# Performance work log

Hardware: AMD Instinct MI355X
Metric: run time of the kernel (lower is better)

The kernel has to match this reference:

```python
import jax, jax.numpy as jnp
from jax import lax
import numpy as np

D_MODEL = 1024
BATCH = 8
SEQ = 4096
DEPTH = 2

CHUNK = 64
NORM_EPS = 1e-5

RWKV_HEAD_DIM = 64
RWKV_WIDTH = D_MODEL
RWKV_HEADS = RWKV_WIDTH // RWKV_HEAD_DIM
RWKV_DECAY_RANK = 64
RWKV_ICL_RANK = 64
RWKV_GATE_RANK = 160
RWKV_GN_EPS = 64e-5

HGRN_HEAD_DIM = 128
HGRN_WIDTH = D_MODEL
HGRN_HEADS = HGRN_WIDTH // HGRN_HEAD_DIM

SSM_WIDTH = 2 * D_MODEL
SSM_HEAD_DIM = 64
SSM_HEADS = SSM_WIDTH // SSM_HEAD_DIM
SSM_GROUPS = 4
SSM_HEADS_PER_GROUP = SSM_HEADS // SSM_GROUPS
SSM_STATE = 128
SSM_CONV_WIDTH = 4
SSM_CONV_DIM = SSM_WIDTH + 2 * SSM_GROUPS * SSM_STATE

N_BRANCHES = 3
FFN_HIDDEN = ((8 * D_MODEL + 3 * 256 - 1) // (3 * 256)) * 256

RWKV_COLS = 3 * RWKV_WIDTH + RWKV_DECAY_RANK + RWKV_ICL_RANK + RWKV_GATE_RANK
HGRN_COLS = 4 * HGRN_WIDTH
SSM_COLS = SSM_WIDTH + SSM_CONV_DIM + SSM_HEADS
GATE_COLS = N_BRANCHES * D_MODEL
OFF_HGRN = RWKV_COLS
OFF_SSM = OFF_HGRN + HGRN_COLS
OFF_GATE = OFF_SSM + SSM_COLS
IN_COLS = OFF_GATE + GATE_COLS


def rmsnorm(x, gain):
    xf = x.astype(jnp.float32)
    y = xf * lax.rsqrt(jnp.mean(xf * xf, axis=-1, keepdims=True) + NORM_EPS)
    return (y * gain.astype(jnp.float32)).astype(x.dtype)


def to_chunks(t):
    b, s = t.shape[:2]
    return jnp.swapaxes(t.reshape(b, s // CHUNK, CHUNK, *t.shape[2:]), 0, 1)


def from_chunks(t):
    n, b = t.shape[:2]
    return jnp.swapaxes(t, 0, 1).reshape(b, n * CHUNK, *t.shape[3:])


def causal_mask():
    return jnp.tril(jnp.ones((CHUNK, CHUNK), dtype=bool))


def rwkv7_mixer(u, mu, w0, w_up, a0, a_up, g_up, k_k, k_a, r_k, gn_w, gn_b):
    b, s, _ = u.shape
    f32 = jnp.float32
    hd = (RWKV_HEADS, RWKV_HEAD_DIM)
    u_prev = jnp.pad(u, ((0, 0), (1, 0), (0, 0)))[:, :-1]
    u = u + (u_prev - u) * mu
    bounds = np.cumsum([RWKV_WIDTH, RWKV_WIDTH, RWKV_WIDTH, RWKV_DECAY_RANK, RWKV_ICL_RANK]).tolist()
    r, k, v, xw, xa, xg = jnp.split(u, bounds, axis=-1)
    log_w = -jnp.exp(-jax.nn.softplus(-(w0 + jnp.tanh(xw) @ w_up)) - 0.5)
    a = jax.nn.sigmoid(a0 + xa @ a_up)
    g = jax.nn.sigmoid(xg) @ g_up
    heads = lambda t: t.astype(f32).reshape(b, s, *hd)
    r, k, v, a, log_w = heads(r), heads(k), heads(v), heads(a), heads(log_w)
    kk = k * k_k.astype(f32).reshape(hd)
    kk = kk / jnp.maximum(jnp.sqrt(jnp.sum(kk * kk, axis=-1, keepdims=True)), 1e-12)
    k = k * (1.0 + (a - 1.0) * k_a.astype(f32).reshape(hd))

    def step(state, inp):
        r_t, w_t, k_t, v_t, ka_t, kb_t = inp
        sa = jnp.einsum('bhvk,bhk->bhv', state, ka_t)
        state = (state * w_t[:, :, None, :] + sa[..., None] * kb_t[:, :, None, :]
                 + v_t[..., None] * k_t[:, :, None, :])
        return state, jnp.einsum('bhvk,bhk->bhv', state, r_t)

    xs = tuple(jnp.moveaxis(t, 1, 0) for t in (r, jnp.exp(log_w), k, v, -kk, kk * a))
    state0 = jnp.zeros((b, RWKV_HEADS, RWKV_HEAD_DIM, RWKV_HEAD_DIM), f32)
    _, o = lax.scan(step, state0, xs)
    o = jnp.moveaxis(o, 0, 1)
    mean = jnp.mean(o, axis=-1, keepdims=True)
    var = jnp.mean(jnp.square(o - mean), axis=-1, keepdims=True)
    o = (o - mean) * lax.rsqrt(var + RWKV_GN_EPS) * gn_w.astype(f32).reshape(hd) + gn_b.astype(f32).reshape(hd)
    o = o + jnp.sum(r * k * r_k.astype(f32), axis=-1, keepdims=True) * v
    return o.reshape(b, s, RWKV_WIDTH).astype(u.dtype) * g


def hgrn2_mixer(u, lb, gn_w):
    b, s, _ = u.shape
    f32 = jnp.float32
    hd = (HGRN_HEADS, HGRN_HEAD_DIM)
    q, f_pre, i, g = jnp.split(u, 4, axis=-1)
    heads = lambda t: t.astype(f32).reshape(b, s, *hd)
    lb = lb.astype(f32).reshape(hd)
    log_f = jnp.logaddexp(jnp.log(lb), jnp.log1p(-lb) + jax.nn.log_sigmoid(heads(f_pre)))
    k = -jnp.expm1(log_f)
    q = jax.nn.silu(heads(q))
    v = heads(i)
    mask = causal_mask()[None, :, :, None, None]

    def step(state, inp):
        q_c, k_c, v_c, lf_c = inp
        cum = jnp.cumsum(lf_c, axis=1)
        decay = jnp.exp(jnp.where(mask, cum[:, :, None] - cum[:, None, :], -jnp.inf))
        scores = jnp.einsum('bthd,btshd,bshd->bths', q_c, decay, k_c)
        o = (jnp.einsum('bths,bshv->bthv', scores, v_c)
             + jnp.einsum('bthd,bhdv->bthv', q_c * jnp.exp(cum), state))
        last = cum[:, -1]
        state = (jnp.exp(last)[..., None] * state
                 + jnp.einsum('bshd,bshv->bhdv', k_c * jnp.exp(last[:, None] - cum), v_c))
        return state, o

    state0 = jnp.zeros((b, HGRN_HEADS, HGRN_HEAD_DIM, HGRN_HEAD_DIM), f32)
    _, o = lax.scan(step, state0, tuple(to_chunks(t) for t in (q, k, v, log_f)))
    o = from_chunks(o)
    o = o * lax.rsqrt(jnp.mean(o * o, axis=-1, keepdims=True) + NORM_EPS) * gn_w.astype(f32).reshape(hd)
    return o.reshape(b, s, HGRN_WIDTH).astype(u.dtype) * jax.nn.sigmoid(g)


def mamba2_mixer(u, conv_w, conv_b, dt_bias, a_log, d_skip, gn_w):
    b, s, _ = u.shape
    f32 = jnp.float32
    gh = (SSM_GROUPS, SSM_HEADS_PER_GROUP)
    z, xbc, dt = jnp.split(u, [SSM_WIDTH, SSM_WIDTH + SSM_CONV_DIM], axis=-1)
    xpad = jnp.pad(xbc, ((0, 0), (SSM_CONV_WIDTH - 1, 0), (0, 0)))
    conv = conv_b + sum(xpad[:, j:j + s] * conv_w[:, j] for j in range(SSM_CONV_WIDTH))
    xbc = jax.nn.silu(conv)
    x, bm, cm = jnp.split(xbc, [SSM_WIDTH, SSM_WIDTH + SSM_GROUPS * SSM_STATE], axis=-1)
    x = x.astype(f32).reshape(b, s, *gh, SSM_HEAD_DIM)
    bm = bm.astype(f32).reshape(b, s, SSM_GROUPS, SSM_STATE)
    cm = cm.astype(f32).reshape(b, s, SSM_GROUPS, SSM_STATE)
    dt = jax.nn.softplus(dt.astype(f32) + dt_bias.astype(f32)).reshape(b, s, *gh)
    log_a = dt * (-jnp.exp(a_log.astype(f32))).reshape(gh)
    mask = causal_mask()[None, :, :, None, None]

    def step(state, inp):
        x_c, b_c, c_c, dt_c, la_c = inp
        cum = jnp.cumsum(la_c, axis=1)
        decay = jnp.exp(jnp.where(mask, cum[:, :, None] - cum[:, None, :], -jnp.inf))
        cb = jnp.einsum('btgn,bsgn->btsg', c_c, b_c)
        y = jnp.einsum('btsg,btsgh,bsgh,bsghp->btghp', cb, decay, dt_c, x_c)
        y = y + jnp.einsum('btgn,bghpn->btghp', c_c, state) * jnp.exp(cum)[..., None]
        last = cum[:, -1]
        w_s = jnp.exp(last[:, None] - cum) * dt_c
        state = (jnp.exp(last)[..., None, None] * state
                 + jnp.einsum('bsgn,bsgh,bsghp->bghpn', b_c, w_s, x_c))
        return state, y

    state0 = jnp.zeros((b, *gh, SSM_HEAD_DIM, SSM_STATE), f32)
    _, y = lax.scan(step, state0, tuple(to_chunks(t) for t in (x, bm, cm, dt, log_a)))
    y = from_chunks(y) + d_skip.astype(f32).reshape(*gh, 1) * x
    y = y.reshape(b, s, SSM_WIDTH) * jax.nn.silu(z.astype(f32))
    y = y.reshape(b, s, SSM_GROUPS, SSM_WIDTH // SSM_GROUPS)
    y = y * lax.rsqrt(jnp.mean(y * y, axis=-1, keepdims=True) + NORM_EPS)
    return (y.reshape(b, s, SSM_WIDTH) * gn_w.astype(f32)).astype(u.dtype)


def setup_inputs(seed: int = 0) -> dict:
    key = jax.random.key(seed)
    ks = iter(jax.random.split(key, 40))
    L, D = DEPTH, D_MODEL
    nrm = lambda shape, scale: scale * jax.random.normal(next(ks), shape, jnp.float32)
    unif = lambda shape, lo, hi: jax.random.uniform(next(ks), shape, jnp.float32, lo, hi)
    x = nrm((BATCH, SEQ, D), 1.0)
    norm_mix = 1.0 + nrm((L, D), 0.02)
    w_in = nrm((L, D, IN_COLS), D ** -0.5)
    rwkv_mu = unif((L, RWKV_COLS), 0.0, 1.0)
    rwkv_w0 = unif((L, RWKV_WIDTH), -4.0, 0.0)
    rwkv_w_up = nrm((L, RWKV_DECAY_RANK, RWKV_WIDTH), 0.5 * RWKV_DECAY_RANK ** -0.5)
    rwkv_a0 = nrm((L, RWKV_WIDTH), 0.5)
    rwkv_a_up = nrm((L, RWKV_ICL_RANK, RWKV_WIDTH), 0.5 * RWKV_ICL_RANK ** -0.5)
    rwkv_g_up = nrm((L, RWKV_GATE_RANK, RWKV_WIDTH), RWKV_GATE_RANK ** -0.5)
    rwkv_k_k = 0.85 + nrm((L, RWKV_WIDTH), 0.02)
    rwkv_k_a = 1.0 + nrm((L, RWKV_WIDTH), 0.02)
    rwkv_r_k = nrm((L, RWKV_HEADS, RWKV_HEAD_DIM), 0.1)
    rwkv_gn_w = 1.0 + nrm((L, RWKV_WIDTH), 0.02)
    rwkv_gn_b = nrm((L, RWKV_WIDTH), 0.02)
    hgrn_lb_logits = nrm((L, HGRN_WIDTH), 0.5)
    hgrn_gn_w = 1.0 + nrm((L, HGRN_WIDTH), 0.02)
    ssm_conv_w = nrm((L, SSM_CONV_DIM, SSM_CONV_WIDTH), SSM_CONV_WIDTH ** -0.5)
    ssm_conv_b = nrm((L, SSM_CONV_DIM), 0.02)
    dt0 = jnp.exp(unif((L, SSM_HEADS), float(np.log(1e-3)), float(np.log(1e-1))))
    ssm_dt_bias = dt0 + jnp.log(-jnp.expm1(-dt0))
    ssm_a_log = jnp.log(unif((L, SSM_HEADS), 1.0, 16.0))
    ssm_d = 1.0 + nrm((L, SSM_HEADS), 0.1)
    ssm_gn_w = 1.0 + nrm((L, SSM_WIDTH), 0.02)
    w_branch = jnp.concatenate([nrm((L, RWKV_WIDTH, D), RWKV_WIDTH ** -0.5),
                                nrm((L, HGRN_WIDTH, D), HGRN_WIDTH ** -0.5),
                                nrm((L, SSM_WIDTH, D), SSM_WIDTH ** -0.5)], axis=1)
    w_out = nrm((L, D, D), D ** -0.5)
    norm_ffn = 1.0 + nrm((L, D), 0.02)
    w_ffn_in = nrm((L, D, 2 * FFN_HIDDEN), D ** -0.5)
    w_ffn_out = nrm((L, FFN_HIDDEN, D), FFN_HIDDEN ** -0.5)
    norm_final = 1.0 + nrm((D,), 0.02)
    return {'x': x, 'norm_mix': norm_mix, 'w_in': w_in,
            'rwkv_mu': rwkv_mu, 'rwkv_w0': rwkv_w0, 'rwkv_w_up': rwkv_w_up, 'rwkv_a0': rwkv_a0,
            'rwkv_a_up': rwkv_a_up, 'rwkv_g_up': rwkv_g_up, 'rwkv_k_k': rwkv_k_k, 'rwkv_k_a': rwkv_k_a,
            'rwkv_r_k': rwkv_r_k, 'rwkv_gn_w': rwkv_gn_w, 'rwkv_gn_b': rwkv_gn_b,
            'hgrn_lb_logits': hgrn_lb_logits, 'hgrn_gn_w': hgrn_gn_w,
            'ssm_conv_w': ssm_conv_w, 'ssm_conv_b': ssm_conv_b, 'ssm_dt_bias': ssm_dt_bias,
            'ssm_a_log': ssm_a_log, 'ssm_d': ssm_d, 'ssm_gn_w': ssm_gn_w,
            'w_branch': w_branch, 'w_out': w_out, 'norm_ffn': norm_ffn,
            'w_ffn_in': w_ffn_in, 'w_ffn_out': w_ffn_out, 'norm_final': norm_final}

# ... rest of the reference not shown
```

## Files before the change

kernel.hip:

```cpp
#include <hip/hip_runtime.h>
#include <hip/hip_cooperative_groups.h>
#include <stdint.h>
#include <stdio.h>
namespace cg = cooperative_groups;

typedef unsigned short u16;
using bf16x8 = __attribute__((ext_vector_type(8))) short;
using f32x4  = __attribute__((ext_vector_type(4))) float;
using u32x4 = __attribute__((ext_vector_type(4))) unsigned int;
using u32x2 = __attribute__((ext_vector_type(2))) unsigned int;

#define DM 1024
#define SEQ 4096
#define TTOK 32768
#define SL 512
#define NSEG 8
#define RS 4096
#define NTHR 256
#ifndef SCANPROBE
#define SCANPROBE 0
#endif

constexpr size_t al(size_t x) { return (x + 255) & ~(size_t)255; }
constexpr size_t WIN = 0;
// ... 376 lines not shown
  u16* pka = (u16*)(p->ws + O_PKA); u16* pkb = (u16*)(p->ws + O_PKB); float* bonus = (float*)(p->ws + O_BONUS);
  const float* mu = p->in[3] + layer * 3360; const float* kk_ = p->in[9] + layer * 1024; const float* ka_ = p->in[10] + layer * 1024;
  const float* rk_ = p->in[11] + layer * 1024;
  {
    u16* sxbc = (u16*)(p->ws + O_SXBC);
    const int gt = bid * NTHR + tidx(), gs = nb * NTHR;
    for (int idx = gt; idx < 8 * 3 * 3072; idx += gs) { int b = idx / 9216, c = idx - b * 9216; sxbc[(size_t)(b * 515) * 3072 + c] = sxbc[(size_t)(b * 515 + 512) * 3072 + c]; }
  }
  const int lane = tidx() & 63, wv = tidx() >> 6;
#pragma unroll 1
  for (int task = bid * 4 + wv; task < RS * 4; task += nb * 4) {
    const int r = task >> 2, col = (task & 3) * 256 + lane * 4;
    const size_t ro = (size_t)((r >> 9) * 513 + 1 + (r & 511)) * 3456 + col;
    f32x4 rc = cvt4(*(const u32x2*)(urw + ro)), rp = cvt4(*(const u32x2*)(urw + ro - 3456));
    f32x4 kc = cvt4(*(const u32x2*)(urw + ro + 1024)), kp = cvt4(*(const u32x2*)(urw + ro - 3456 + 1024));
    f32x4 vc = cvt4(*(const u32x2*)(urw + ro + 2048)), vp = cvt4(*(const u32x2*)(urw + ro - 3456 + 2048));
    f32x4 a = cvt4(*(const u32x2*)(rwa + (size_t)r * 1024 + col));
    f32x4 rr = rc + (rp - rc) * *(const f32x4*)(mu + col);
    f32x4 k = kc + (kp - kc) * *(const f32x4*)(mu + 1024 + col);
    f32x4 vv = vc + (vp - vc) * *(const f32x4*)(mu + 2048 + col);
    f32x4 kkv = k * *(const f32x4*)(kk_ + col);
    float n2 = red16(kkv[0] * kkv[0] + kkv[1] * kkv[1] + kkv[2] * kkv[2] + kkv[3] * kkv[3]);
    const float inv = 1.f / fmaxf(sqrtf(n2), 1e-12f);
    f32x4 kkn = kkv * inv;
    f32x4 kmod = k * (1.f + (a - 1.f) * *(const f32x4*)(ka_ + col));
    f32x4 bt = rr * kmod * *(const f32x4*)(rk_ + col);
    float bn = red16(bt[0] + bt[1] + bt[2] + bt[3]);
    const size_t o = (size_t)r * 1024 + col;
    *(u32x2*)(pr + o) = pack4(rr[0], rr[1], rr[2], rr[3]);
    *(u32x2*)(pk + o) = pack4(kmod[0], kmod[1], kmod[2], kmod[3]);
    *(u32x2*)(pv + o) = pack4(vv[0], vv[1], vv[2], vv[3]);
    *(u32x2*)(pka + o) = pack4(-kkn[0], -kkn[1], -kkn[2], -kkn[3]);
    *(u32x2*)(pkb + o) = pack4(kkn[0] * a[0], kkn[1] * a[1], kkn[2] * a[2], kkn[3] * a[3]);
    if ((lane & 15) == 0) bonus[r * 16 + (col >> 6)] = bn;
  }
}

struct ScanArgs {
  const u16 *pr, *pk, *pka, *pkb, *pv;
  const float *pw, *pvs;
  u16* po; float* state;
  int sr, sk, sab, sv, sw, svs, so;
};
#define TB 16
template <int KD, bool DELTA, bool WSCALAR, bool KFROMW, int LPR>
__device__ __forceinline__ void scan_task(const ScanArgs& a, bool first, bool save, char* smem) {
  constexpr int RB = 256 / LPR, GV = RB / 4; constexpr int KE = KD / LPR, NQ = KE / 4, NG = KD / 64, G4 = KD / 4;
  constexpr int OFF_R = 0, OFF_K = KD;
  constexpr int OFF_W = KFROMW ? KD : 2 * KD;
  constexpr int OFF_KA = OFF_W + (WSCALAR ? 0 : KD);
  constexpr int OFF_KB = OFF_KA + (DELTA ? KD : 0);
  constexpr int OFF_V = OFF_KB + (DELTA ? KD : 0);
  constexpr int OFF_S = OFF_V + RB;
  constexpr int STR = OFF_S + 4;
  float* buf0 = (float*)smem; float* buf1 = buf0 + TB * STR; float* obuf = buf1 + TB * STR;
  const int tid = tidx(), ks = tid & (LPR - 1), vr = tid / LPR;
  u32x2 gr[NG], gk[NG], gka[NG], gkb[NG], gv; f32x4 gw[NG]; float gsw = 0.f, gsv = 0.f;
  gv.x = gv.y = 0;
#define LOAD_BLK(blk_) { \
    const int row = (blk_) * TB; \
    _Pragma("unroll") for (int i = 0; i < NG; i++) { \
      const int g = tid + 256 * i, step = g / G4, e4 = g % G4; \
      gr[i] = *(const u32x2*)(a.pr + (size_t)(row + step) * a.sr + e4 * 4); \
      if (!KFROMW) gk[i] = *(const u32x2*)(a.pk + (size_t)(row + step) * a.sk + e4 * 4); \
      if (!WSCALAR) gw[i] = *(const f32x4*)(a.pw + (size_t)(row + step) * a.sw + e4 * 4); \
      if (DELTA) { gka[i] = *(const u32x2*)(a.pka + (size_t)(row + step) * a.sab + e4 * 4); gkb[i] = *(const u32x2*)(a.pkb + (size_t)(row + step) * a.sab + e4 * 4); } \
    } \
    if (tid < TB * GV) { const int step = tid / GV, e4 = tid % GV; gv = *(const u32x2*)(a.pv + (size_t)(row + step) * a.sv + e4 * 4); } \
    if (WSCALAR && tid < TB) { gsw = a.pw[(size_t)(row + tid) * a.sw]; gsv = a.pvs[(size_t)(row + tid) * a.svs]; } }
#define STORE_BLK(buf_) { \
    float* bufp = (buf_); \
    _Pragma("unroll") for (int i = 0; i < NG; i++) { \
      const int g = tid + 256 * i, step = g / G4, e4 = g % G4; \
      float* d = bufp + step * STR + e4 * 4; \
      *(f32x4*)(d + OFF_R) = cvt4(gr[i]); \
      if (!KFROMW) *(f32x4*)(d + OFF_K) = cvt4(gk[i]); \
      if (!WSCALAR) *(f32x4*)(d + OFF_W) = gw[i]; \
      if (DELTA) { *(f32x4*)(d + OFF_KA) = cvt4(gka[i]); *(f32x4*)(d + OFF_KB) = cvt4(gkb[i]); } \
    } \
    if (tid < TB * GV) { const int step = tid / GV, e4 = tid % GV; *(f32x4*)(bufp + step * STR + OFF_V + e4 * 4) = cvt4(gv); } \
    if (WSCALAR && tid < TB) { bufp[tid * STR + OFF_S] = gsw; bufp[tid * STR + OFF_S + 1] = gsv; } }
  float S[KE];
  if (first) {
#pragma unroll
    for (int e = 0; e < KE; e++) S[e] = 0.f;
  } else {
#pragma unroll
    for (int q = 0; q < NQ; q++) { float4 t = *(const float4*)(a.state + (size_t)vr * KD + q * (LPR * 4) + ks * 4); S[q * 4] = t.x; S[q * 4 + 1] = t.y; S[q * 4 + 2] = t.z; S[q * 4 + 3] = t.w; }
  }
  LOAD_BLK(0)
  __syncthreads();
  STORE_BLK(buf0)
  __syncthreads();
  constexpr int NBLK = SL / TB;
  for (int blk = 0; blk < NBLK; blk++) {
    float* buf = (blk & 1) ? buf1 : buf0;
    if (blk + 1 < NBLK) LOAD_BLK(blk + 1)
    {
      float rv1[KE], kb1[KE], kv[2][KE], wv[2][KE], kav[2][KE], vtv[2], wsv[2], vsv[2];
#define LD_STEP(slot, st_) { const float* sp = buf + (st_) * STR; \
        _Pragma("unroll") for (int q = 0; q < NQ; q++) { \
          if (!WSCALAR) { f32x4 u = *(const f32x4*)(sp + OFF_W + q * (LPR * 4) + ks * 4); wv[slot][q * 4] = u[0]; wv[slot][q * 4 + 1] = u[1]; wv[slot][q * 4 + 2] = u[2]; wv[slot][q * 4 + 3] = u[3]; } \
          if (!KFROMW) { f32x4 u = *(const f32x4*)(sp + OFF_K + q * (LPR * 4) + ks * 4); kv[slot][q * 4] = u[0]; kv[slot][q * 4 + 1] = u[1]; kv[slot][q * 4 + 2] = u[2]; kv[slot][q * 4 + 3] = u[3]; } \
          if (DELTA) { f32x4 u = *(const f32x4*)(sp + OFF_KA + q * (LPR * 4) + ks * 4); kav[slot][q * 4] = u[0]; kav[slot][q * 4 + 1] = u[1]; kav[slot][q * 4 + 2] = u[2]; kav[slot][q * 4 + 3] = u[3]; \
                     } \
        } \
        vtv[slot] = sp[OFF_V + vr]; \
        if (WSCALAR) { wsv[slot] = sp[OFF_S]; vsv[slot] = sp[OFF_S + 1]; } }
      LD_STEP(0, 0)
#define DO_STEP(cs, step_) { \
        { const float* spr = buf + (step_) * STR; _Pragma("unroll") for (int q = 0; q < NQ; q++) { f32x4 t = *(const f32x4*)(spr + OFF_R + q * (LPR * 4) + ks * 4); rv1[q * 4] = t[0]; rv1[q * 4 + 1] = t[1]; rv1[q * 4 + 2] = t[2]; rv1[q * 4 + 3] = t[3]; \
            if (DELTA) { f32x4 x = *(const f32x4*)(spr + OFF_KB + q * (LPR * 4) + ks * 4); kb1[q * 4] = x[0]; kb1[q * 4 + 1] = x[1]; kb1[q * 4 + 2] = x[2]; kb1[q * 4 + 3] = x[3]; } } } \
        float vt = vtv[cs]; \
        if (WSCALAR) vt *= vsv[cs]; \
        if (DELTA) { \
          float sa0 = 0.f, sa1 = 0.f, sa2 = 0.f, sa3 = 0.f; \
          _Pragma("unroll") for (int e = 0; e < KE; e += 2) { sa0 = fmaf(S[e], kav[cs][e], sa0); sa1 = fmaf(S[e + 1], kav[cs][e + 1], sa1); } \
          _Pragma("unroll") for (int e = 0; e < KE; e++) S[e] = fmaf(S[e], wv[cs][e], vt * kv[cs][e]); \
          float sa = (LPR == 8) ? red8((sa0 + sa1) + (sa2 + sa3)) : red4((sa0 + sa1) + (sa2 + sa3)); \
          _Pragma("unroll") for (int e = 0; e < KE; e++) S[e] = fmaf(sa, kb1[e], S[e]); \
        } else { \
          _Pragma("unroll") for (int e = 0; e < KE; e++) { \
            float w = WSCALAR ? wsv[cs] : wv[cs][e]; \
            float k = KFROMW ? (1.f - wv[cs][e]) : kv[cs][e]; \
            S[e] = fmaf(S[e], w, vt * k); } \
        } \
        float o0 = 0.f, o1 = 0.f, o2 = 0.f, o3 = 0.f; \
        _Pragma("unroll") for (int e = 0; e < KE; e += 2) { o0 = fmaf(S[e], rv1[e], o0); o1 = fmaf(S[e + 1], rv1[e + 1], o1); } \
        float o = (LPR == 8) ? red8((o0 + o1) + (o2 + o3)) : red4((o0 + o1) + (o2 + o3)); \
        if (ks == 0) obuf[(step_) * RB + vr] = o; }
#pragma unroll 1
      for (int step = 0; step < TB; step += 2) {
        LD_STEP(1, step + 1)
        DO_STEP(0, step)
        if (step + 2 < TB) LD_STEP(0, step + 2)
        DO_STEP(1, step + 1)
      }
    }
    __syncthreads();
    {
      const int row = blk * TB;
#pragma unroll
      for (int i = 0; i < TB * RB / 512; i++) { const int idx = (tid + 256 * i) * 2, step = idx / RB, v2 = idx % RB; *(unsigned*)(a.po + (size_t)(row + step) * a.so + v2) = pk2(obuf[idx], obuf[idx + 1]); }
    }
    if (blk + 1 < NBLK) STORE_BLK((blk & 1) ? buf0 : buf1)
    __syncthreads();
  }
  if (save)
#pragma unroll
  for (int q = 0; q < NQ; q++) { float4 t; t.x = S[q * 4]; t.y = S[q * 4 + 1]; t.z = S[q * 4 + 2]; t.w = S[q * 4 + 3]; *(float4*)(a.state + (size_t)vr * KD + q * (LPR * 4) + ks * 4) = t; }
}


struct ChunkArgs { const u16 *q, *k, *v; const float* lf; u16* o; float* state; int ld, ldlf; float expA; };
#define QLD 136
#define KHLD 72
template <bool SSM>
__device__ __forceinline__ void chunk_task(const ChunkArgs& a, bool first, bool save, char* smem) {
  u16* QT = (u16*)smem;
  u16* KT = QT + 64 * QLD;
  u16* KH = KT + 64 * QLD;
  u16* VT = KH + 128 * KHLD;
  u16* ST = VT + 32 * KHLD;
  float* gam = (float*)(ST + 32 * QLD); float* em = gam + 128; float* cum = gam + 256; float* dts = gam + 512;
  const int tid = tidx(), lane = tid & 63, g = lane >> 4, c = lane & 15;
  const int w = __builtin_amdgcn_readfirstlane(tid >> 6);
  f32x4 accS[2][2];
#pragma unroll
  for (int i = 0; i < 2; i++)
#pragma unroll
    for (int j = 0; j < 2; j++)
      accS[i][j] = first ? (f32x4){0.f, 0.f, 0.f, 0.f} : *(const f32x4*)(a.state + (size_t)((i * 2 + j) * 256 + tid) * 4);
  float rcn[32]; u16 qan[32], kan[32]; u32x4 cqn[4], ckn[4], vvn; float dtn = 0.f;
#define CH_PREFETCH(chn_) { const int rp = (chn_) * 64; \
    if (!SSM) { const int d = tid & 127, half = tid >> 7; \
      const float* lfp = a.lf + (size_t)(rp + half * 32) * a.ldlf + d; \
      const u16* qp = a.q + (size_t)(rp + half * 32) * a.ld + d; const u16* kp = a.k + (size_t)(rp + half * 32) * a.ld + d; \
      _Pragma("unroll") for (int i = 0; i < 32; i++) rcn[i] = lfp[(size_t)i * a.ldlf]; \
      _Pragma("unroll") for (int i = 0; i < 32; i++) { qan[i] = qp[(size_t)i * a.ld]; kan[i] = kp[(size_t)i * a.ld]; } \
    } else { \
      _Pragma("unroll") for (int i = 0; i < 4; i++) { const int id = tid + 256 * i, s = id >> 4, cc = id & 15; \
        cqn[i] = *(const u32x4*)(a.q + (size_t)(rp + s) * a.ld + cc * 8); ckn[i] = *(const u32x4*)(a.k + (size_t)(rp + s) * a.ld + cc * 8); } \
      if (tid < 64) dtn = a.lf[(size_t)(rp + tid) * a.ldlf]; \
    } \
    { const int s = tid & 63, vg = tid >> 6; vvn = *(const u32x4*)(a.v + (size_t)(rp + s) * a.ld + vg * 8); } }
  CH_PREFETCH(0)
#pragma unroll 1
  for (int ch = 0; ch < SL / 64; ch++) {
    const int r0 = ch * 64;
    float rc[32]; float kf[32]; float rc63 = 0.f;
    if (!SSM) {
      const int d = tid & 127, half = tid >> 7;
#pragma unroll
      for (int i = 0; i < 32; i++) rc[i] = rcn[i];
      float tot = 0.f;
      if (half == 0) {
        float acc = 0.f;
#pragma unroll
        for (int i = 31; i >= 0; i--) { float l = rc[i]; tot += l; rc[i] = acc; acc -= l; }
        em[d] = __expf(tot);
      } else {
        float acc = 0.f;
#pragma unroll
        for (int i = 0; i < 32; i++) { acc += rc[i]; rc[i] = acc; }
        tot = acc;
      }
      cum[half * 128 + d] = tot;
#pragma unroll
      for (int i = 0; i < 32; i++) {
        const int s = half * 32 + i;
        float qv = bf2f(qan[i]); kf[i] = bf2f(kan[i]);
        float r = rc[i];
        QT[s * QLD + d] = f2bf(qv * __expf(fminf(r, 80.f)));
        KT[s * QLD + d] = f2bf(kf[i] * __expf(fminf(-r, 80.f)));
      }
    } else {
#pragma unroll
      for (int i = 0; i < 4; i++) {
        const int id = tid + 256 * i, s = id >> 4, cc = id & 15;
        *(u32x4*)(QT + s * QLD + cc * 8) = cqn[i];
        *(u32x4*)(KT + s * QLD + cc * 8) = ckn[i];
      }
      if (tid < 64) {
        float dtv = dtn;
        float x = -dtv * a.expA;
#pragma unroll
        for (int o = 1; o < 64; o <<= 1) { float y = __shfl_up(x, o); if (lane >= o) x += y; }
        cum[tid] = x; dts[tid] = dtv;
      }
    }
    {
      const int s = tid & 63, vg = tid >> 6;
      u32x4 vv = vvn;
#pragma unroll
      for (int j = 0; j < 4; j++) { VT[(vg * 8 + 2 * j) * KHLD + s] = (u16)(vv[j] & 0xffffu); VT[(vg * 8 + 2 * j + 1) * KHLD + s] = (u16)(vv[j] >> 16); }
    }
    __syncthreads();
#pragma unroll
    for (int dt2 = 0; dt2 < 2; dt2++) {
      const int d0 = (2 * w + dt2) * 16 + 4 * g;
      f32x4 e4 = (f32x4){1.f, 1.f, 1.f, 1.f};
      if (!SSM) e4 = *(const f32x4*)(em + d0);
#pragma unroll
      for (int vt = 0; vt < 2; vt++) {
        f32x4 sv = accS[dt2][vt] * e4;
        u32x2 pk; pk.x = pk2(sv[0], sv[1]); pk.y = pk2(sv[2], sv[3]);
        *(u32x2*)(ST + (16 * vt + c) * QLD + d0) = pk;
      }
    }
    if (!SSM) {
      const int d = tid & 127, half = tid >> 7;
      const float t0 = cum[d], t1 = cum[128 + d];
      rc63 = t1;
      if (half == 0) gam[d] = __expf(t0 + t1);
#pragma unroll
      for (int i = 0; i < 32; i++) KH[d * KHLD + half * 32 + i] = f2bf(kf[i] * __expf(rc63 - rc[i]));
    }
    if (SSM) {
      const int s = tid & 63, ng = tid >> 6;
      const float sc = __expf(cum[63] - cum[s]) * dts[s];
#pragma unroll
      for (int i = 0; i < 4; i++) {
        u32x4 kk = *(const u32x4*)(KT + s * QLD + ng * 32 + i * 8);
#pragma unroll
        for (int j = 0; j < 4; j++) {
          const int n = ng * 32 + i * 8 + 2 * j;
          KH[n * KHLD + s] = f2bf(__uint_as_float(kk[j] << 16) * sc);
          KH[(n + 1) * KHLD + s] = f2bf(__uint_as_float(kk[j] & 0xffff0000u) * sc);
        }
      }
    }
    __syncthreads();
    if (ch + 1 < SL / 64) CH_PREFETCH(ch + 1)
    {
      const int t = 16 * w + c;
      bf16x8 bq[4];
#pragma unroll
      for (int ks = 0; ks < 4; ks++) bq[ks] = *(const bf16x8*)(QT + t * QLD + ks * 32 + g * 8);
      f32x4 accp[4];
#pragma unroll
      for (int st = 0; st < 4; st++) {
        accp[st] = (f32x4){0.f, 0.f, 0.f, 0.f};
        if (st <= w) {
#pragma unroll
          for (int ks = 0; ks < 4; ks++) {
            bf16x8 ak = *(const bf16x8*)(KT + (16 * st + c) * QLD + ks * 32 + g * 8);
            accp[st] = __builtin_amdgcn_mfma_f32_16x16x32_bf16(ak, bq[ks], accp[st], 0, 0, 0);
          }
        }
      }
      float cumt = 0.f;
      if (SSM) cumt = cum[t];
#pragma unroll
      for (int st = 0; st < 4; st++)
#pragma unroll
        for (int r = 0; r < 4; r++) {
          const int s = 16 * st + 4 * g + r;
          float v = accp[st][r];
          if (SSM) v *= __expf(fminf(cumt - cum[s], 0.f)) * dts[s];
          accp[st][r] = (s <= t) ? v : 0.f;
        }
      bf16x8 bp[2];
#pragma unroll
      for (int a2 = 0; a2 < 2; a2++)
#pragma unroll
        for (int j = 0; j < 4; j++) { bp[a2][j] = (short)f2bf(accp[2 * a2][j]); bp[a2][4 + j] = (short)f2bf(accp[2 * a2 + 1][j]); }
      f32x4 acco[2], acco2[2];
#pragma unroll
      for (int vt = 0; vt < 2; vt++) {
        acco[vt] = (f32x4){0.f, 0.f, 0.f, 0.f}; acco2[vt] = (f32x4){0.f, 0.f, 0.f, 0.f};
#pragma unroll
        for (int a2 = 0; a2 < 2; a2++) {
          if (2 * a2 <= w) {
            const u16* vp = VT + (16 * vt + c) * KHLD + 32 * a2 + 4 * g;
            u32x2 lo = *(const u32x2*)vp, hi = *(const u32x2*)(vp + 16);
            u32x4 cmb; cmb.x = lo.x; cmb.y = lo.y; cmb.z = hi.x; cmb.w = hi.y;
            bf16x8 av = __builtin_bit_cast(bf16x8, cmb);
            acco[vt] = __builtin_amdgcn_mfma_f32_16x16x32_bf16(av, bp[a2], acco[vt], 0, 0, 0);
          }
        }
#pragma unroll
        for (int ks = 0; ks < 4; ks++) {
          bf16x8 as = *(const bf16x8*)(ST + (16 * vt + c) * QLD + ks * 32 + g * 8);
          if (SSM) acco2[vt] = __builtin_amdgcn_mfma_f32_16x16x32_bf16(as, bq[ks], acco2[vt], 0, 0, 0);
          else acco[vt] = __builtin_amdgcn_mfma_f32_16x16x32_bf16(as, bq[ks], acco[vt], 0, 0, 0);
        }
        f32x4 ov = acco[vt];
        if (SSM) ov += __expf(cumt) * acco2[vt];
        *(u32x2*)(a.o + (size_t)(r0 + t) * 4096 + 16 * vt + 4 * g) = pack4v(ov);
      }
#pragma unroll
      for (int dt2 = 0; dt2 < 2; dt2++) {
        const int d0 = (2 * w + dt2) * 16;
        f32x4 gm;
        if (SSM) { float gs = __expf(cum[63]); gm = (f32x4){gs, gs, gs, gs}; }
        else gm = *(const f32x4*)(gam + d0 + 4 * g);
#pragma unroll
        for (int vt = 0; vt < 2; vt++) accS[dt2][vt] *= gm;
#pragma unroll
        for (int a2 = 0; a2 < 2; a2++) {
          bf16x8 ak = *(const bf16x8*)(KH + (d0 + c) * KHLD + 32 * a2 + 8 * g);
#pragma unroll
          for (int vt = 0; vt < 2; vt++) {
            bf16x8 bv = *(const bf16x8*)(VT + (16 * vt + c) * KHLD + 32 * a2 + 8 * g);
            accS[dt2][vt] = __builtin_amdgcn_mfma_f32_16x16x32_bf16(ak, bv, accS[dt2][vt], 0, 0, 0);
          }
        }
      }
    }
    __syncthreads();
  }
  if (save)
#pragma unroll
  for (int i = 0; i < 2; i++)
#pragma unroll
    for (int j = 0; j < 2; j++) *(f32x4*)(a.state + (size_t)((i * 2 + j) * 256 + tid) * 4) = accS[i][j];
}

__device__ __forceinline__ void chunk_dispatch(PP p, int layer, int seg, int ct, bool first, bool save, char* smem) {
  u16* so = (u16*)(p->ws + O_SO);
  ChunkArgs a;
  if (ct < 256) {
    const int vs = ct & 3, h = (ct >> 2) & 7, b = ct >> 5;
    const size_t ro = (size_t)b * SL * 1024 + h * 128;
    a.q = (const u16*)(p->ws + O_HQ) + ro; a.k = (const u16*)(p->ws + O_HK) + ro; a.v = (const u16*)(p->ws + O_HV) + ro + vs * 32;
    a.lf = (const float*)(p->ws + O_HW) + ro; a.o = so + (size_t)b * SL * 4096 + 1024 + h * 128 + vs * 32;
    a.state = (float*)(p->ws + O_STHG) + (size_t)ct * 4096; a.ld = 1024; a.ldlf = 1024; a.expA = 0.f;
    chunk_task<false>(a, first, save, smem);
  } else {
    const int t2 = ct - 256, vs = t2 & 1, hd = (t2 >> 1) & 31, b = t2 >> 6, g = hd >> 3;
    const u16* x2 = (const u16*)(p->ws + ((seg & 1) ? O_SX22 : O_SX2)) + (size_t)b * SL * 3072;
    a.q = x2 + 2560 + g * 128; a.k = x2 + 2048 + g * 128; a.v = x2 + hd * 64 + vs * 32;
    a.lf = (const float*)(p->ws + O_SDT) + (size_t)b * SL * 32 + hd; a.o = so + (size_t)b * SL * 4096 + 2048 + hd * 64 + vs * 32;
    a.state = (float*)(p->ws + O_STSS) + (size_t)t2 * 4096; a.ld = 3072; a.ldlf = 32; a.expA = __expf(p->in[19][layer * 32 + hd]);
    chunk_task<true>(a, first, save, smem);
  }
}
__device__ __forceinline__ void rwkv_dispatch(PP p, int task, bool first, bool save, char* smem) {
  u16* so = (u16*)(p->ws + O_SO);
  ScanArgs a;
  const int h = task & 15, b = task >> 4;
  const size_t ro = (size_t)b * SL * 1024 + h * 64;
  a.pr = (const u16*)(p->ws + O_PR) + ro; a.pk = (const u16*)(p->ws + O_PK) + ro; a.pka = (const u16*)(p->ws + O_PKA) + ro; a.pkb = (const u16*)(p->ws + O_PKB) + ro;
  a.pv = (const u16*)(p->ws + O_PV) + ro; a.pw = (const float*)(p->ws + O_RWW) + ro; a.pvs = nullptr;
  a.po = so + (size_t)b * SL * 4096 + h * 64; a.state = (float*)(p->ws + O_STRW) + (size_t)(b * 16 + h) * 4096;
  a.sr = a.sk = a.sab = a.sv = a.sw = 1024; a.svs = 0; a.so = 4096;
  __builtin_amdgcn_s_setprio(3);
  scan_task<64, true, false, false, 4>(a, first, save, smem);
  __builtin_amdgcn_s_setprio(0);
}
template <int BR> __device__ __forceinline__ void merge_tile(PP p, int layer, int seg, int t, char* smem);
__device__ __forceinline__ void merge_item(PP p, int layer, int seg, int t, char* smem);
__device__ __forceinline__ void ph_scan(PP p, int layer, int seg, int bid, int nb, char* smem, volatile LAS unsigned* bw) {
  const bool first = (seg == 0);
  unsigned* ctr = (unsigned*)(p->ws + O_BAR) + 3520;
  const unsigned base = (unsigned)(layer * NSEG + seg) * (unsigned)(1024 + nb);
  {
    u16* urw = (u16*)(p->ws + O_URW);
    const int gt = bid * NTHR + tidx(), gs = nb * NTHR;
    for (int idx = gt; idx < 8 * 3456; idx += gs) { int b = idx / 3456, c = idx - b * 3456; urw[(size_t)(b * 513) * 3456 + c] = urw[(size_t)(b * 513 + 512) * 3456 + c]; }
  }
  if (bid < 128) { rwkv_dispatch(p, bid, first, true, smem); __syncthreads(); }
#pragma unroll 1
  for (;;) {
    if (tidx() == 0) *bw = __hip_atomic_fetch_add(ctr, 1u, __ATOMIC_RELAXED, __HIP_MEMORY_SCOPE_AGENT);
    __syncthreads();
    const unsigned it = *bw - base;
    __syncthreads();
    if (it >= 1024u) break;
    if (it < 256u) { if (seg > 0) merge_item(p, layer, seg - 1, (int)it, smem); }
    else chunk_dispatch(p, layer, seg, (int)it - 256, first, true, smem);
    __syncthreads();
  }
}

__device__ __forceinline__ void ph_post(PP p, int layer, int seg, int bid, int nb) {
  const u16* so = (const u16*)(p->ws + O_SO); u16* y = (u16*)(p->ws + O_Y);
  const int lane = tidx() & 63, wv = tidx() >> 6;
  const u16* pv = (const u16*)(p->ws + O_PV); const u16* rwg = (const u16*)(p->ws + O_RWG); const float* bonus = (const float*)(p->ws + O_BONUS);
  const float* gnw = p->in[12] + layer * 1024; const float* gnb = p->in[13] + layer * 1024;
  const u16* hg = (const u16*)(p->ws + ((seg & 1) ? O_HG2 : O_HG)); const float* hgn = p->in[15] + layer * 1024;
  const u16* sx2 = (const u16*)(p->ws + ((seg & 1) ? O_SX22 : O_SX2)); const u16* sz = (const u16*)(p->ws + ((seg & 1) ? O_SZ2 : O_SZ));
  const float* dsk = p->in[20] + layer * 32; const float* sgn = p->in[21] + layer * 2048;
#pragma unroll 1
  for (int task = bid * 4 + wv; task < RS * 12; task += nb * 4) {
    const int r = task / 12, s = task - r * 12;
    if (s < 4) {
      const int col = s * 256 + lane * 4;
      f32x4 o = cvt4(*(const u32x2*)(so + (size_t)r * 4096 + col));
      const float mean = red16(o[0] + o[1] + o[2] + o[3]) * (1.f / 64.f);
      f32x4 d = o - mean;
      const float var = red16(d[0] * d[0] + d[1] * d[1] + d[2] * d[2] + d[3] * d[3]) * (1.f / 64.f);
      f32x4 on = d * rsqrtf(var + 64e-5f) * *(const f32x4*)(gnw + col) + *(const f32x4*)(gnb + col);
      on += bonus[r * 16 + (col >> 6)] * cvt4(*(const u32x2*)(pv + (size_t)r * 1024 + col));
      on *= cvt4(*(const u32x2*)(rwg + (size_t)r * 1024 + col));
      *(u32x2*)(y + (size_t)r * 4096 + col) = pack4(on[0], on[1], on[2], on[3]);
    } else if (s < 8) {
      const int c = (s - 4) * 256 + lane * 4;
      f32x4 o = cvt4(*(const u32x2*)(so + (size_t)r * 4096 + 1024 + c));
      float ss = red16(o[0] * o[0] + o[1] * o[1] + o[2] * o[2] + o[3] * o[3]);
      ss += __shfl_xor(ss, 16);
      const float rstd = rsqrtf(ss * (1.f / 128.f) + 1e-5f);
      f32x4 on = o * rstd * *(const f32x4*)(hgn + c) * cvt4(*(const u32x2*)(hg + (size_t)r * 1024 + c));
      *(u32x2*)(y + (size_t)r * 4096 + 1024 + c) = pack4(on[0], on[1], on[2], on[3]);
    } else {
      const int g = s - 8, ch = g * 512 + lane * 8;
      const u32x4 orw = *(const u32x4*)(so + (size_t)r * 4096 + 2048 + ch);
      u32x2 oa; oa.x = orw.x; oa.y = orw.y; u32x2 ob; ob.x = orw.z; ob.y = orw.w;
      f32x4 o0 = cvt4(oa), o1 = cvt4(ob);
      u32x4 xr = *(const u32x4*)(sx2 + (size_t)r * 3072 + ch), zr = *(const u32x4*)(sz + (size_t)r * 2048 + ch);
      u32x2 t0; t0.x = xr.x; t0.y = xr.y; u32x2 t1; t1.x = xr.z; t1.y = xr.w;
      u32x2 z0; z0.x = zr.x; z0.y = zr.y; u32x2 z1; z1.x = zr.z; z1.y = zr.w;
      const float dk = dsk[ch >> 6];
      f32x4 y0 = (o0 + dk * cvt4(t0)) * cvt4(z0), y1 = (o1 + dk * cvt4(t1)) * cvt4(z1);
      float ss = y0[0] * y0[0] + y0[1] * y0[1] + y0[2] * y0[2] + y0[3] * y0[3] + y1[0] * y1[0] + y1[1] * y1[1] + y1[2] * y1[2] + y1[3] * y1[3];
      ss = red16(ss); ss += __shfl_xor(ss, 16); ss += __shfl_xor(ss, 32);
      const float rstd = rsqrtf(ss * (1.f / 512.f) + 1e-5f);
      y0 = y0 * rstd * *(const f32x4*)(sgn + ch); y1 = y1 * rstd * *(const f32x4*)(sgn + ch + 4);
      u32x4 ov; ov.x = pk2(y0[0], y0[1]); ov.y = pk2(y0[2], y0[3]); ov.z = pk2(y1[0], y1[1]); ov.w = pk2(y1[2], y1[3]);
      *(u32x4*)(y + (size_t)r * 4096 + 2048 + ch) = ov;
    }
  }
}

#define MT_ROW(row) ((size_t)(((row) >> 9) * 515 + 3 + ((row) & 511)) * 1536)
template <int BR>
__device__ __forceinline__ void merge_tile(PP p, int layer, int seg, int t, char* smem) {
  const u16* W = (const u16*)(p->ws + O_W) + WBR;
  const u16* Y = (const u16*)(p->ws + O_Y); const u16* gp = (const u16*)(p->ws + ((seg & 1) ? O_GATES2 : O_GATES)) + BR * 1024; u16* mg = (u16*)(p->ws + O_MERGED);
  float* mt = (float*)(p->ws + O_SXBC);
  constexpr int k0 = BR * 1024, nkt = BR == 2 ? 64 : 32;
  const int m0 = (t & 31) * 128, n0 = (t >> 5) * 128;
  f32x4 acc[4][4]; ACC_ZERO(acc);
  gemm_kloop(Y + (size_t)m0 * 4096 + k0, 4096, W + (size_t)n0 * 4096 + k0, 4096, nkt, acc, smem);
  EPI_LOOP2({ l0[j] = cvt4(*(const u32x2*)(gp + (size_t)row * 3072 + col)); if (BR > 0) l1[j] = *(const f32x4*)(mt + MT_ROW(row) + col); else l1[j] = f4z(); },
            { const f32x4 gsum = l1[j] + l0[j] * v; if (BR < 2) *(f32x4*)(mt + MT_ROW(row) + col) = gsum; else *(u32x2*)(mg + (size_t)row * 1024 + col) = pack4v(gsum); })
}
__device__ __forceinline__ void merge_item(PP p, int layer, int seg, int t, char* smem) {
  merge_tile<0>(p, layer, seg, t, smem);
  merge_tile<1>(p, layer, seg, t, smem);
  merge_tile<2>(p, layer, seg, t, smem);
}
__device__ __forceinline__ void ph_merge(PP p, int layer, int seg, int bid, int nb, char* smem) {
#pragma unroll 1
  for (int t = bid; t < 256; t += nb) merge_item(p, layer, seg, t, smem);
}
__device__ __forceinline__ void ph_out(PP p, int layer, int seg, int bid, int nb, char* smem) {
  const u16* W = (const u16*)(p->ws + O_W) + WOUT;
  const u16* mg = (const u16*)(p->ws + O_MERGED);
  const float* xs = layer == 0 ? p->in[0] : p->out;
  for (int t = bid; t < 256; t += nb) {
    const int m0 = (t & 31) * 128, n0 = (t >> 5) * 128;
    f32x4 acc[4][4]; ACC_ZERO(acc);
    gemm_kloop(mg + (size_t)m0 * 1024, 1024, W + (size_t)n0 * 1024, 1024, 32, acc, smem);
    EPI_LOOP2({ size_t gr = (size_t)(row >> 9) * SEQ + seg * SL + (row & 511); l0[j] = *(const f32x4*)(xs + gr * 1024 + col); },
              { size_t gr = (size_t)(row >> 9) * SEQ + seg * SL + (row & 511); *(f32x4*)(p->out + gr * 1024 + col) = l0[j] + v; })
  }
}
__device__ __forceinline__ void ph_ffi(PP p, int layer, int bid, int nb, char* smem) {
  const u16* W = (const u16*)(p->ws + O_W) + WFFI;
  const u16* H2 = (const u16*)(p->ws + O_H2); u16* hid = (u16*)(p->ws + O_HID);
  for (int t = bid; t < 128 * 44; t += nb) {
    const int m0 = (t & 127) * 256, n0 = (t >> 7) * 128;
    f32x4 acc[8][4]; ACC_ZERO(acc);
    gemm_kloop(H2 + (size_t)m0 * 1024, 1024, W + (size_t)n0 * 1024, 1024, 32, acc, smem);
    const int lane = tidx() & 63, wave = tidx() >> 6, wm = wave >> 1, wn = wave & 1;
#pragma unroll
    for (int i = 0; i < 8; i++)
#pragma unroll
      for (int j = 0; j < 4; j += 2) {
        const int row = m0 + wm * 128 + i * 16 + (lane & 15);
        const int ng = n0 + wn * 64 + j * 16 + (lane >> 4) * 4;
        const int hc = (ng >> 5) * 16 + (ng & 15);
        const f32x4 g = acc[i][j], u = acc[i][j + 1];
        *(u32x2*)(hid + (size_t)row * 2816 + hc) = pack4v(g * sigm4(g) * u);
      }
  }
}
__device__ __forceinline__ void ph_ffo(PP p, int layer, int bid, int nb, char* smem) {
  const u16* W = (const u16*)(p->ws + O_W) + WFFO;
  const u16* hid = (const u16*)(p->ws + O_HID);
  for (int t = bid; t < 128 * 8; t += nb) {
    const int m0 = (t & 127) * 256, n0 = (t >> 7) * 128;
    f32x4 acc[8][4]; ACC_ZERO(acc);
    gemm_kloop(hid + (size_t)m0 * 2816, 2816, W + (size_t)n0 * 2816, 2816, 88, acc, smem);
    float* outp = p->out;
    EPI_LOOP2({ l0[j] = *(const f32x4*)(outp + (size_t)row * 1024 + col); }, { *(f32x4*)(outp + (size_t)row * 1024 + col) = l0[j] + v; })
  }
}

__device__ __forceinline__ void ph_norm1(PP p, int layer, int seg, int bid, int nb) {
  if (seg == 0) {
    u16* urw = (u16*)(p->ws + O_URW); u16* sxbc = (u16*)(p->ws + O_SXBC);
    const int gt = bid * NTHR + tidx(), gs = nb * NTHR;
    for (int idx = gt; idx < 8 * 3456; idx += gs) { int b = idx / 3456, c = idx - b * 3456; urw[(size_t)(b * 513) * 3456 + c] = 0; }
    for (int idx = gt; idx < 8 * 9216; idx += gs) { int b = idx / 9216, c = idx - b * 9216; sxbc[(size_t)(b * 515) * 3072 + c] = 0; }
  }
  rmsnorm_rows(layer == 0 ? p->in[0] : p->out, p->in[1] + layer * 1024, (u16*)(p->ws + O_H), nullptr, RS, 0, seg, bid, nb);
}

#define XB_TMO      128
// ... 142 lines not shown
```

Baseline: 10.59 ms.

## Add specialized RWKV-7 scan with two state rows per thread and 8-lane reductions

Replaces the generic templated scan used for RWKV-7 heads with a dedicated routine. Each thread now holds two value rows of the 64x64 state, 8 elements each, split across 8 lanes. The routine software-pipelines the shared-memory operand loads across step pairs and uses 8-lane reductions. The aim is shorter dependency chains and more independent work per thread on the serial recurrence, which is the critical path of the scan phase. In exchange it raises register pressure and duplicates scan logic that the generic template already covers.

```diff
diff --git a/kernel.hip b/kernel.hip
--- a/kernel.hip
+++ b/kernel.hip
@@ -552,6 +552,90 @@
 }
 
 
+__device__ __forceinline__ void rwkv_scan2(const ScanArgs& a, bool first, bool save, char* smem) {
+  constexpr int OFF_R = 0, OFF_K = 64, OFF_W = 128, OFF_KA = 192, OFF_KB = 256, OFF_V = 320, STR = 388;
+  float* buf0 = (float*)smem; float* buf1 = buf0 + TB * STR; float* obuf = buf1 + TB * STR;
+  const int tid = tidx(), ks = tid & 7, vr = tid >> 3;
+  const int sstep = tid >> 4, se4 = tid & 15;
+  u32x2 gr, gk, gka, gkb, gv; f32x4 gw;
+#define R2_LOAD(blk_) { const size_t rw_ = (size_t)((blk_) * TB + sstep); \
+    gr = *(const u32x2*)(a.pr + rw_ * a.sr + se4 * 4); gk = *(const u32x2*)(a.pk + rw_ * a.sk + se4 * 4); \
+    gw = *(const f32x4*)(a.pw + rw_ * a.sw + se4 * 4); \
+    gka = *(const u32x2*)(a.pka + rw_ * a.sab + se4 * 4); gkb = *(const u32x2*)(a.pkb + rw_ * a.sab + se4 * 4); \
+    gv = *(const u32x2*)(a.pv + rw_ * a.sv + se4 * 4); }
+#define R2_STORE(buf_) { float* d_ = (buf_) + sstep * STR + se4 * 4; \
+    *(f32x4*)(d_ + OFF_R) = cvt4(gr); *(f32x4*)(d_ + OFF_K) = cvt4(gk); *(f32x4*)(d_ + OFF_W) = gw; \
+    *(f32x4*)(d_ + OFF_KA) = cvt4(gka); *(f32x4*)(d_ + OFF_KB) = cvt4(gkb); *(f32x4*)(d_ + OFF_V) = cvt4(gv); }
+  float S0[8], S1[8];
+#pragma unroll
+  for (int q = 0; q < 2; q++) {
+    f32x4 t0 = first ? f4z() : *(const f32x4*)(a.state + (size_t)vr * 64 + q * 32 + ks * 4);
+    f32x4 t1 = first ? f4z() : *(const f32x4*)(a.state + (size_t)(vr + 32) * 64 + q * 32 + ks * 4);
+#pragma unroll
+    for (int j = 0; j < 4; j++) { S0[q * 4 + j] = t0[j]; S1[q * 4 + j] = t1[j]; }
+  }
+  R2_LOAD(0)
+  __syncthreads();
+  R2_STORE(buf0)
+  __syncthreads();
+  constexpr int NBLK = SL / TB;
+#pragma unroll 1
+  for (int blk = 0; blk < NBLK; blk++) {
+    float* buf = (blk & 1) ? buf1 : buf0;
+    if (blk + 1 < NBLK) R2_LOAD(blk + 1)
+    {
+      float rv1[8], kb1[8], kv[2][8], wv[2][8], kav[2][8], vt0[2], vt1[2];
+#define R2_LD(slot, st_) { const float* sp = buf + (st_) * STR; \
+        _Pragma("unroll") for (int q = 0; q < 2; q++) { \
+          f32x4 u = *(const f32x4*)(sp + OFF_W + q * 32 + ks * 4); f32x4 x = *(const f32x4*)(sp + OFF_K + q * 32 + ks * 4); f32x4 y = *(const f32x4*)(sp + OFF_KA + q * 32 + ks * 4); \
+          _Pragma("unroll") for (int j = 0; j < 4; j++) { wv[slot][q * 4 + j] = u[j]; kv[slot][q * 4 + j] = x[j]; kav[slot][q * 4 + j] = y[j]; } } \
+        vt0[slot] = sp[OFF_V + vr]; vt1[slot] = sp[OFF_V + vr + 32]; }
+#define R2_DO(cs, step_) { \
+        { const float* spr = buf + (step_) * STR; _Pragma("unroll") for (int q = 0; q < 2; q++) { \
+            f32x4 t = *(const f32x4*)(spr + OFF_R + q * 32 + ks * 4); f32x4 x = *(const f32x4*)(spr + OFF_KB + q * 32 + ks * 4); \
+            _Pragma("unroll") for (int j = 0; j < 4; j++) { rv1[q * 4 + j] = t[j]; kb1[q * 4 + j] = x[j]; } } } \
+        float a0 = 0.f, a1 = 0.f, b0 = 0.f, b1 = 0.f; \
+        _Pragma("unroll") for (int e = 0; e < 8; e += 2) { a0 = fmaf(S0[e], kav[cs][e], a0); a1 = fmaf(S0[e + 1], kav[cs][e + 1], a1); \
+                                                            b0 = fmaf(S1[e], kav[cs][e], b0); b1 = fmaf(S1[e + 1], kav[cs][e + 1], b1); } \
+        const float v0 = vt0[cs], v1 = vt1[cs]; \
+        _Pragma("unroll") for (int e = 0; e < 8; e++) { S0[e] = fmaf(S0[e], wv[cs][e], v0 * kv[cs][e]); S1[e] = fmaf(S1[e], wv[cs][e], v1 * kv[cs][e]); } \
+        const float sa0 = red8(a0 + a1), sa1 = red8(b0 + b1); \
+        _Pragma("unroll") for (int e = 0; e < 8; e++) { S0[e] = fmaf(sa0, kb1[e], S0[e]); S1[e] = fmaf(sa1, kb1[e], S1[e]); } \
+        float c0 = 0.f, c1 = 0.f, d0 = 0.f, d1 = 0.f; \
+        _Pragma("unroll") for (int e = 0; e < 8; e += 2) { c0 = fmaf(S0[e], rv1[e], c0); c1 = fmaf(S0[e + 1], rv1[e + 1], c1); \
+                                                            d0 = fmaf(S1[e], rv1[e], d0); d1 = fmaf(S1[e + 1], rv1[e + 1], d1); } \
+        const float o0 = red8(c0 + c1), o1 = red8(d0 + d1); \
+        if (ks == 0) { obuf[(step_) * 64 + vr] = o0; obuf[(step_) * 64 + vr + 32] = o1; } }
+      R2_LD(0, 0)
+#pragma unroll 1
+      for (int step = 0; step < TB; step += 2) {
+        R2_LD(1, step + 1)
+        R2_DO(0, step)
+        if (step + 2 < TB) R2_LD(0, step + 2)
+        R2_DO(1, step + 1)
+      }
+    }
+    __syncthreads();
+    {
+      const int row = blk * TB;
+#pragma unroll
+      for (int i = 0; i < 2; i++) { const int idx = (tid + 256 * i) * 2, step = idx >> 6, v2 = idx & 63; *(unsigned*)(a.po + (size_t)(row + step) * a.so + v2) = pk2(obuf[idx], obuf[idx + 1]); }
+    }
+    if (blk + 1 < NBLK) R2_STORE((blk & 1) ? buf0 : buf1)
+    __syncthreads();
+  }
+  if (save) {
+#pragma unroll
+    for (int q = 0; q < 2; q++) {
+      f32x4 t0, t1;
+#pragma unroll
+      for (int j = 0; j < 4; j++) { t0[j] = S0[q * 4 + j]; t1[j] = S1[q * 4 + j]; }
+      *(f32x4*)(a.state + (size_t)vr * 64 + q * 32 + ks * 4) = t0;
+      *(f32x4*)(a.state + (size_t)(vr + 32) * 64 + q * 32 + ks * 4) = t1;
+    }
+  }
+}
+
 struct ChunkArgs { const u16 *q, *k, *v; const float* lf; u16* o; float* state; int ld, ldlf; float expA; };
 #define QLD 136
 #define KHLD 72
@@ -786,7 +870,7 @@
   a.po = so + (size_t)b * SL * 4096 + h * 64; a.state = (float*)(p->ws + O_STRW) + (size_t)(b * 16 + h) * 4096;
   a.sr = a.sk = a.sab = a.sv = a.sw = 1024; a.svs = 0; a.so = 4096;
   __builtin_amdgcn_s_setprio(3);
-  scan_task<64, true, false, false, 4>(a, first, save, smem);
+  rwkv_scan2(a, first, save, smem);
   __builtin_amdgcn_s_setprio(0);
 }
 template <int BR> __device__ __forceinline__ void merge_tile(PP p, int layer, int seg, int t, char* smem);
```

After: 10.45 ms. About the same (-1.4%).
